# Optimization experiments

Measured on AMD Instinct MI355X. Metric: run time of the kernel, lower is better.

The kernel has to match this reference:

```python
"""One hybrid decoder layer with parallel head groups (Hymba-style integration).

The normalised residual stream feeds ONE combined input projection whose columns are
partitioned between two head groups:
  * group A (8 heads x 64): native sparse attention (compressed-block, gathered top-k
    selected-block and sliding-window branches, own K/V per branch, sigmoid gates),
  * group B (512 channels = 8 channel groups x 64): short gated convolution
    y = B * conv_w3(C * h),
and each group has its own SiLU gate path (Mamba-style widening). The gated group
outputs are concatenated and mapped back by ONE output projection, then added to x.

Inputs : x (BATCH, SEQ, D_MODEL) float32; every weight carries a leading DEPTH axis.
Output : (BATCH, SEQ, D_MODEL).
"""
import jax, jax.numpy as jnp
from jax import lax
import numpy as np

D_MODEL = 1024
BATCH = 8
SEQ = 4096
DEPTH = 1

D_MIX = D_MODEL
HEAD_DIM = 64
NSA_HEADS = 8
NSA_KV_HEADS = 2
NSA_GROUP = NSA_HEADS // NSA_KV_HEADS
D_NSA = NSA_HEADS * HEAD_DIM
D_KV = NSA_KV_HEADS * HEAD_DIM
D_CONV = D_MIX - D_NSA
CONV_WIDTH = 3
N_BRANCH = 3
ROPE_THETA = 500000.0
ROT_DIM = HEAD_DIM // 4
CMP_LEN = 32
CMP_STRIDE = 16
CMP_HIDDEN = 2 * HEAD_DIM
SEL_BLOCK = 64
SEL_TOPK = 16
WINDOW = 512
Q_BLOCK = 64
EPS = 1e-6
NEG_INF = -1e30
FORCE_SCORE = 1e9
SPLIT_SIZES = (D_NSA, 6 * D_KV, N_BRANCH * NSA_HEADS, D_NSA, D_CONV, D_CONV, D_CONV, D_CONV)
D_IN = sum(SPLIT_SIZES)
SPLIT_POINTS = tuple(int(v) for v in np.cumsum(SPLIT_SIZES)[:-1])


def rms_norm(x, w):
    xf = x.astype(jnp.float32)
    xf = xf * lax.rsqrt(jnp.mean(xf * xf, axis=-1, keepdims=True) + EPS)
    return (xf * w.astype(jnp.float32)).astype(x.dtype)


def apply_rope(x, pos):
    inv_freq = ROPE_THETA ** (-jnp.arange(0, ROT_DIM, 2, dtype=jnp.float32) / ROT_DIM)
    ang = pos.astype(jnp.float32)[:, None] * inv_freq[None, :]
    cos = jnp.cos(ang)[:, None, :]
    sin = jnp.sin(ang)[:, None, :]
    xr = x[..., :ROT_DIM].astype(jnp.float32)
    x1, x2 = xr[..., :ROT_DIM // 2], xr[..., ROT_DIM // 2:]
    rot = jnp.concatenate([x1 * cos - x2 * sin, x2 * cos + x1 * sin], axis=-1)
    return jnp.concatenate([rot.astype(x.dtype), x[..., ROT_DIM:]], axis=-1)


def masked_softmax(s, mask):
    p = jax.nn.softmax(jnp.where(mask, s, NEG_INF), axis=-1)
    return jnp.where(mask, p, 0.0)


def compress_blocks(kv, pos_emb, w1, b1, w2):
    B_, S_, G_, dh = kv.shape
    halves = kv.reshape(B_, S_ // CMP_STRIDE, CMP_STRIDE, G_, dh)
    blocks = jnp.concatenate([halves[:, :-1], halves[:, 1:]], axis=2)
    blocks = blocks + pos_emb[None, None, :, None, :]
    nc = blocks.shape[1]
    flat = jnp.moveaxis(blocks, 3, 2).reshape(B_, nc, G_, CMP_LEN * dh)
    hid = jax.nn.silu(jnp.einsum('bcgf,fh->bcgh', flat, w1) + b1)
    return jnp.einsum('bcgh,hd->bcgd', hid, w2)


def cmp_sel_overlap(nc, ns):
    cs = jnp.arange(nc) * CMP_STRIDE
    ce = cs + CMP_LEN
    ss = jnp.arange(ns) * SEL_BLOCK
    se = ss + SEL_BLOCK
    ov = jnp.clip(jnp.minimum(ce[:, None], se[None, :]) - jnp.maximum(cs[:, None], ss[None, :]), 0)
    return ov.astype(jnp.float32) / CMP_LEN


def hybrid_layer(x, norm_w, w_in, q_norm_w, k_norm_w, cmp_k_pos, cmp_k_w1, cmp_k_b1, cmp_k_w2,
                 cmp_v_pos, cmp_v_w1, cmp_v_b1, cmp_v_w2, conv_w, conv_b, w_out):
    B_, S_, _ = x.shape
    G, R, dh = NSA_KV_HEADS, NSA_GROUP, HEAD_DIM
    nc = S_ // CMP_STRIDE - 1
    ns = S_ // SEL_BLOCK
    n_sel = min(SEL_TOPK, ns)
    nqb = S_ // Q_BLOCK

    h = rms_norm(x, norm_w)
    proj = jnp.einsum('bsd,de->bse', h, w_in)
    q, kv_all, gate_logits, nsa_z, cv_h, cv_b, cv_c, cv_z = jnp.split(proj, SPLIT_POINTS, axis=-1)

    pos = jnp.arange(S_)
    q = apply_rope(rms_norm(q.reshape(B_, S_, NSA_HEADS, dh), q_norm_w), pos)
    k_c, v_c, k_s, v_s, k_w, v_w = [t.reshape(B_, S_, G, dh) for t in jnp.split(kv_all, 6, axis=-1)]
    cmp_end = jnp.arange(nc) * CMP_STRIDE + (CMP_LEN - 1)
    k_c = apply_rope(rms_norm(compress_blocks(k_c, cmp_k_pos, cmp_k_w1, cmp_k_b1, cmp_k_w2),
                              k_norm_w[0]), cmp_end)
    v_c = compress_blocks(v_c, cmp_v_pos, cmp_v_w1, cmp_v_b1, cmp_v_w2)
    k_s = apply_rope(rms_norm(k_s, k_norm_w[1]), pos)
    k_w = apply_rope(rms_norm(k_w, k_norm_w[2]), pos)
    k_sel_blk = k_s.reshape(B_, ns, SEL_BLOCK, G, dh).transpose(0, 3, 1, 2, 4)
    v_sel_blk = v_s.reshape(B_, ns, SEL_BLOCK, G, dh).transpose(0, 3, 1, 2, 4)
    pad = ((0, 0), (WINDOW, 0), (0, 0), (0, 0))
    k_w_pad = jnp.pad(k_w, pad)
    v_w_pad = jnp.pad(v_w, pad)
    overlap = cmp_sel_overlap(nc, ns)
    scale = HEAD_DIM ** -0.5
    b_ix = jnp.arange(B_)[:, None, None, None]
    g_ix = jnp.arange(G)[None, :, None, None]
    blk = jnp.arange(ns)
    tok_in_blk = jnp.arange(SEL_BLOCK)
    win_off = jnp.arange(Q_BLOCK + WINDOW)

    def query_block(args):
        qb, i = args
        t = i * Q_BLOCK + jnp.arange(Q_BLOCK)
        s_c = jnp.einsum('bgqrd,bcgd->bgqrc', qb, k_c).astype(jnp.float32) * scale
        p_c = masked_softmax(s_c, (cmp_end[None, :] <= t[:, None])[None, None, :, None, :])
        o_cmp = jnp.einsum('bgqrc,bcgd->bgqrd', p_c.astype(v_c.dtype), v_c)
        imp = jnp.einsum('bgqrc,cn->bgqn', p_c, overlap)
        cur = t[:, None] // SEL_BLOCK
        forced = (blk[None, :] == 0) | (blk[None, :] == cur) | (blk[None, :] == cur - 1)
        visible = blk[None, :] * SEL_BLOCK <= t[:, None]
        imp = jnp.where(forced, FORCE_SCORE, jnp.where(visible, imp, -1.0))
        _, idx = lax.top_k(imp, n_sel)
        k_g = k_sel_blk[b_ix, g_ix, idx]
        v_g = v_sel_blk[b_ix, g_ix, idx]
        s_s = jnp.einsum('bgqrd,bgqnld->bgqrnl', qb, k_g).astype(jnp.float32) * scale
        tok = idx[..., None] * SEL_BLOCK + tok_in_blk
        mask_s = tok <= t[None, None, :, None, None]
        n_tok = n_sel * SEL_BLOCK
        p_s = masked_softmax(s_s.reshape(B_, G, Q_BLOCK, R, n_tok),
                             mask_s.reshape(B_, G, Q_BLOCK, 1, n_tok))
        o_slc = jnp.einsum('bgqrm,bgqmd->bgqrd', p_s.astype(v_g.dtype),
                           v_g.reshape(B_, G, Q_BLOCK, n_tok, dh))
        start = i * Q_BLOCK
        k_wb = lax.dynamic_slice_in_dim(k_w_pad, start, Q_BLOCK + WINDOW, axis=1)
        v_wb = lax.dynamic_slice_in_dim(v_w_pad, start, Q_BLOCK + WINDOW, axis=1)
        key_pos = start - WINDOW + win_off
        mask_w = ((key_pos[None, :] <= t[:, None]) & (key_pos[None, :] > t[:, None] - WINDOW)
                  & (key_pos[None, :] >= 0))
        s_w = jnp.einsum('bgqrd,bkgd->bgqrk', qb, k_wb).astype(jnp.float32) * scale
        p_w = masked_softmax(s_w, mask_w[None, None, :, None, :])
        o_win = jnp.einsum('bgqrk,bkgd->bgqrd', p_w.astype(v_wb.dtype), v_wb)
        return o_cmp, o_slc, o_win

    q_blocks = q.reshape(B_, nqb, Q_BLOCK, G, R, dh).transpose(1, 0, 3, 2, 4, 5)
    o_cmp, o_slc, o_win = lax.map(query_block, (q_blocks, jnp.arange(nqb)))

    def unblock(o):
        return o.transpose(1, 0, 3, 2, 4, 5).reshape(B_, S_, NSA_HEADS, dh)

    gates = jax.nn.sigmoid(gate_logits.astype(jnp.float32)).astype(x.dtype)
    gates = gates.reshape(B_, S_, NSA_HEADS, N_BRANCH)
    o_nsa = (gates[..., 0:1] * unblock(o_cmp) + gates[..., 1:2] * unblock(o_slc)
             + gates[..., 2:3] * unblock(o_win))
    o_nsa = o_nsa.reshape(B_, S_, D_NSA) * jax.nn.silu(nsa_z)

    u = cv_c * cv_h
    conv = lax.conv_general_dilated(u, conv_w[:, None, :], window_strides=(1,),
                                    padding=[(CONV_WIDTH - 1, 0)],
                                    dimension_numbers=('NWC', 'WIO', 'NWC'),
                                    feature_group_count=D_CONV) + conv_b
    o_conv = cv_b * conv * jax.nn.silu(cv_z)

    mix = jnp.concatenate([o_nsa, o_conv], axis=-1)
    return x + jnp.einsum('bse,ed->bsd', mix, w_out)


def setup_inputs(seed: int = 0) -> dict:
    key = jax.random.key(seed)
    ks = jax.random.split(key, 17)
    L = DEPTH

    def nrm(k, shape, scale):
        return jax.random.normal(k, shape, jnp.float32) * scale

    f_in = CMP_LEN * HEAD_DIM
    return {
        "x": nrm(ks[0], (BATCH, SEQ, D_MODEL), 1.0),
        "norm_w": 1.0 + nrm(ks[1], (L, D_MODEL), 0.01),
        "w_in": nrm(ks[2], (L, D_MODEL, D_IN), D_MODEL ** -0.5),
        "q_norm_w": 1.0 + nrm(ks[3], (L, HEAD_DIM), 0.01),
        "k_norm_w": 1.0 + nrm(ks[4], (L, N_BRANCH, HEAD_DIM), 0.01),
        "cmp_k_pos": nrm(ks[5], (L, CMP_LEN, HEAD_DIM), 0.02),
        "cmp_k_w1": nrm(ks[6], (L, f_in, CMP_HIDDEN), f_in ** -0.5),
        "cmp_k_b1": nrm(ks[7], (L, CMP_HIDDEN), 0.01),
        "cmp_k_w2": nrm(ks[8], (L, CMP_HIDDEN, HEAD_DIM), CMP_HIDDEN ** -0.5),
        "cmp_v_pos": nrm(ks[9], (L, CMP_LEN, HEAD_DIM), 0.02),
        "cmp_v_w1": nrm(ks[10], (L, f_in, CMP_HIDDEN), f_in ** -0.5),
        "cmp_v_b1": nrm(ks[11], (L, CMP_HIDDEN), 0.01),
        "cmp_v_w2": nrm(ks[12], (L, CMP_HIDDEN, HEAD_DIM), CMP_HIDDEN ** -0.5),
        "conv_w": nrm(ks[13], (L, CONV_WIDTH, D_CONV), CONV_WIDTH ** -0.5),
        "conv_b": nrm(ks[14], (L, D_CONV), 0.01),
        "w_out": nrm(ks[15], (L, D_MIX, D_MODEL), D_MIX ** -0.5),
    }


def reference(x, norm_w, w_in, q_norm_w, k_norm_w, cmp_k_pos, cmp_k_w1, cmp_k_b1, cmp_k_w2,
              cmp_v_pos, cmp_v_w1, cmp_v_b1, cmp_v_w2, conv_w, conv_b, w_out):
    for l in range(DEPTH):
        x = hybrid_layer(x, norm_w[l], w_in[l], q_norm_w[l], k_norm_w[l], cmp_k_pos[l],
                         cmp_k_w1[l], cmp_k_b1[l], cmp_k_w2[l], cmp_v_pos[l], cmp_v_w1[l],
                         cmp_v_b1[l], cmp_v_w2[l], conv_w[l], conv_b[l], w_out[l])
    return x
```

## Files before the change

### kernel.hip

```cpp
#include <hip/hip_runtime.h>
#include <hip/hip_cooperative_groups.h>
#include <cstdio>
#include <cstdint>
namespace cg = cooperative_groups;

#ifndef FUSED
#define FUSED 1
#endif
#define REP0 1
#define REP1 1
#define REP2 1
#define REP3 1
#define REP4 1

#define DI __device__ __forceinline__
typedef unsigned short u16;
using bf16x8 = __attribute__((ext_vector_type(8))) short;
using s16x4 = __attribute__((ext_vector_type(4))) short;
using f32x4 = __attribute__((ext_vector_type(4))) float;
using f32x16 = __attribute__((ext_vector_type(16))) float;
using u32x4 = __attribute__((ext_vector_type(4))) unsigned;
using u32x2 = __attribute__((ext_vector_type(2))) unsigned;
typedef __bf16 bf2_t __attribute__((ext_vector_type(2)));
typedef float fl2_t __attribute__((ext_vector_type(2)));

constexpr int NTHREADS = 512;
constexpr int SEQ = 4096, DM = 1024, DIN = 3864, NROWS = 32768;
constexpr int LDK = 1088;
constexpr float EPS = 1e-6f;
constexpr float QSCALE = 0.125f * 1.4426950408889634f;
constexpr int SMEM_BYTES = 148480;

__constant__ float c_invf[8] = {1.0f, 0.1939227432012558f, 0.03760603070259094f, 0.007292664609849453f,
                                0.0014142135623842478f, 0.00027424818836152554f, 5.3182957344688475e-05f, 1.0313385246263351e-05f};

DI unsigned cvtpk(float lo, float hi) {
  fl2_t f = {lo, hi};
  bf2_t b = __builtin_convertvector(f, bf2_t);
  return __builtin_bit_cast(unsigned, b);
}
DI u16 f2bf(float x) { return (u16)(cvtpk(x, 0.f) & 0xffffu); }
DI float bf2f(u16 v) { return __uint_as_float(((unsigned)v) << 16); }
DI float bflo(unsigned v) { return __uint_as_float(v << 16); }
DI float bfhi(unsigned v) { return __uint_as_float(v & 0xffff0000u); }
DI float sigmoidf_(float v) { return __builtin_amdgcn_rcpf(1.0f + __builtin_amdgcn_exp2f(-1.4426950408889634f * v)); }
DI float siluf_(float v) { return v * __builtin_amdgcn_rcpf(1.0f + __builtin_amdgcn_exp2f(-1.4426950408889634f * v)); }
DI void glds16(const void* g, unsigned lds_base) {
  unsigned sv;
  asm volatile("s_mov_b32 %0, m0\n\ts_mov_b32 m0, %2\n\ts_nop 0\n\tglobal_load_lds_dwordx4 %1, off\n\ts_mov_b32 m0, %0" : "=&s"(sv) : "v"(g), "s"(lds_base) : "memory");
}
#define MFMA16(a, b, c) __builtin_amdgcn_mfma_f32_16x16x32_bf16((a), (b), (c), 0, 0, 0)
#define MFMA32(a, b, c) __builtin_amdgcn_mfma_f32_32x32x16_bf16((a), (b), (c), 0, 0, 0)

struct Params {
  const float *x, *norm_w, *w_in, *q_norm_w, *k_norm_w, *ck_pos, *ck_w1, *ck_b1, *ck_w2, *cv_pos, *cv_w1, *cv_b1, *cv_w2, *conv_w, *conv_b, *w_out;
  float* out;
  char* ws;
};
constexpr size_t al256(size_t v) { return (v + 255) & ~(size_t)255; }
constexpr size_t OFF_xb = 0;
DI u16* ws_xb(const Params& p) { return (u16*)(p.ws + OFF_xb); }
constexpr size_t OFF_winT = OFF_xb + al256((size_t)NROWS * LDK * 2);
DI u16* ws_winT(const Params& p) { return (u16*)(p.ws + OFF_winT); }
constexpr size_t OFF_woutT = OFF_winT + al256((size_t)4096 * LDK * 2);
DI u16* ws_woutT(const Params& p) { return (u16*)(p.ws + OFF_woutT); }
constexpr size_t OFF_w1kT = OFF_woutT + al256((size_t)1024 * LDK * 2);
DI u16* ws_w1kT(const Params& p) { return (u16*)(p.ws + OFF_w1kT); }
constexpr size_t OFF_w1vT = OFF_w1kT + al256((size_t)128 * 2048 * 2);
DI u16* ws_w1vT(const Params& p) { return (u16*)(p.ws + OFF_w1vT); }
constexpr size_t OFF_w2kT = OFF_w1vT + al256((size_t)128 * 2048 * 2);
DI u16* ws_w2kT(const Params& p) { return (u16*)(p.ws + OFF_w2kT); }
constexpr size_t OFF_w2vT = OFF_w2kT + al256((size_t)64 * 128 * 2);
DI u16* ws_w2vT(const Params& p) { return (u16*)(p.ws + OFF_w2vT); }
constexpr size_t OFF_Q = OFF_w2vT + al256((size_t)64 * 128 * 2);
DI u16* ws_Q(const Params& p) { return (u16*)(p.ws + OFF_Q); }
constexpr size_t OFF_Ks = OFF_Q + al256((size_t)NROWS * 512 * 2);
DI u16* ws_Ks(const Params& p) { return (u16*)(p.ws + OFF_Ks); }
constexpr size_t OFF_Kw = OFF_Ks + al256((size_t)16 * 4096 * 64 * 2);
DI u16* ws_Kw(const Params& p) { return (u16*)(p.ws + OFF_Kw); }
constexpr size_t OFF_Vst = OFF_Kw + al256((size_t)16 * 4096 * 64 * 2);
DI u16* ws_Vst(const Params& p) { return (u16*)(p.ws + OFF_Vst); }
constexpr size_t OFF_Vwt = OFF_Vst + al256((size_t)16 * 4096 * 64 * 2);
DI u16* ws_Vwt(const Params& p) { return (u16*)(p.ws + OFF_Vwt); }
constexpr size_t OFF_kcraw = OFF_Vwt + al256((size_t)16 * 4096 * 64 * 2);
DI u16* ws_kcraw(const Params& p) { return (u16*)(p.ws + OFF_kcraw); }
constexpr size_t OFF_vcraw = OFF_kcraw + al256((size_t)16 * 4096 * 64 * 2 + 4096);
DI u16* ws_vcraw(const Params& p) { return (u16*)(p.ws + OFF_vcraw); }
constexpr size_t OFF_Kc = OFF_vcraw + al256((size_t)16 * 4096 * 64 * 2 + 4096);
DI u16* ws_Kc(const Params& p) { return (u16*)(p.ws + OFF_Kc); }
constexpr size_t OFF_Vct = OFF_Kc + al256((size_t)16 * 256 * 64 * 2);
DI u16* ws_Vct(const Params& p) { return (u16*)(p.ws + OFF_Vct); }
constexpr size_t OFF_zs = OFF_Vct + al256((size_t)16 * 256 * 64 * 2);
DI u16* ws_zs(const Params& p) { return (u16*)(p.ws + OFF_zs); }
constexpr size_t OFF_cvb = OFF_zs + al256((size_t)NROWS * 512 * 2);
DI u16* ws_cvb(const Params& p) { return (u16*)(p.ws + OFF_cvb); }
constexpr size_t OFF_mix = OFF_cvb + al256((size_t)NROWS * 2048 * 2);
DI u16* ws_mix(const Params& p) { return (u16*)(p.ws + OFF_mix); }
constexpr size_t OFF_rs = OFF_mix + al256((size_t)NROWS * LDK * 2);
DI float* ws_rs(const Params& p) { return (float*)(p.ws + OFF_rs); }
constexpr size_t OFF_ckpart = OFF_rs + al256((size_t)NROWS * 4);
DI float* ws_ckpart(const Params& p) { return (float*)(p.ws + OFF_ckpart); }
constexpr size_t OFF_rope = OFF_ckpart + al256((size_t)16 * 128 * 4);
DI float* ws_rope(const Params& p) { return (float*)(p.ws + OFF_rope); }
constexpr size_t OFF_gates = OFF_rope + al256((size_t)4096 * 8 * 2 * 4);
DI float* ws_gates(const Params& p) { return (float*)(p.ws + OFF_gates); }
constexpr size_t OFF_counter = OFF_gates + al256((size_t)NROWS * 24 * 4);
DI unsigned* ws_counter(const Params& p) { return (unsigned*)(p.ws + OFF_counter); }
constexpr size_t OFF_bar = OFF_counter + al256((size_t)256);
DI unsigned* ws_bar(const Params& p) { return (unsigned*)(p.ws + OFF_bar); }
constexpr size_t WS_TOTAL = OFF_bar + al256((size_t)3456 * 4);


DI void transpose_tile(const float* __restrict__ src, u16* __restrict__ dst, int K, int N, const float* __restrict__ scale, int kt, int nt, char* smem, int ldd) {
  float* tile = (float*)smem;
  const int tid = threadIdx.x;
#pragma unroll
  for (int i = 0; i < 8; ++i) {
    const int kk = i * 8 + (tid >> 6), nn = tid & 63, n = nt * 64 + nn, k = kt * 64 + kk;
    float v = (n < N) ? src[(size_t)k * N + n] : 0.f;
    if (scale) v *= scale[k];
    tile[kk * 65 + nn] = v;
  }
  __syncthreads();
#pragma unroll
  for (int i = 0; i < 8; ++i) {
    const int nn = i * 8 + (tid >> 6), kk = tid & 63;
    dst[(size_t)(nt * 64 + nn) * ldd + kt * 64 + kk] = f2bf(tile[kk * 65 + nn]);
  }
  __syncthreads();
}

__device__ void phase_prep(const Params& p, char* smem, int bid, int nb) {
  int tid_ = threadIdx.x; asm volatile("" : "+v"(tid_));
  const int tid = tid_, lane = tid & 63, wid = __builtin_amdgcn_readfirstlane(tid >> 6);
  constexpr int J_X = 1024, J_TW = 1024, J_TO = 256, J_T1 = 64, J_T2 = 2, J_CK = 16, J_ROPE = 64;
  constexpr int TOTAL = J_X + J_TW + J_TO + 2 * J_T1 + 2 * J_T2 + J_CK + J_ROPE;
  if (bid == 0 && tid < 8) ws_counter(p)[tid] = 0u;
  for (int j = bid; j < TOTAL; j += nb) {
    int jj = j;
    if (jj < J_X) {
      const int row0 = jj * 32 + wid * 4;
      float4 v[4][4]; float ss[4];
#pragma unroll
      for (int r = 0; r < 4; ++r) {
        const float4* xr = (const float4*)(p.x + (size_t)(row0 + r) * DM);
#pragma unroll
        for (int i = 0; i < 4; ++i) v[r][i] = xr[i * 64 + lane];
      }
#pragma unroll
      for (int r = 0; r < 4; ++r) {
        float a = 0.f;
#pragma unroll
        for (int i = 0; i < 4; ++i) a += v[r][i].x * v[r][i].x + v[r][i].y * v[r][i].y + v[r][i].z * v[r][i].z + v[r][i].w * v[r][i].w;
#pragma unroll
        for (int o = 32; o >= 1; o >>= 1) a += __shfl_xor(a, o);
        ss[r] = a;
      }
#pragma unroll
      for (int r = 0; r < 4; ++r) {
        if (lane == 0) ws_rs(p)[row0 + r] = rsqrtf(ss[r] * (1.0f / DM) + EPS);
#pragma unroll
        for (int i = 0; i < 4; ++i) {
          u32x2 o; o[0] = cvtpk(v[r][i].x, v[r][i].y); o[1] = cvtpk(v[r][i].z, v[r][i].w);
          const int rr_ = row0 + r;
          *(u32x2*)(ws_xb(p) + ((size_t)((rr_ >> 8) * 16 + i * 4 + (lane >> 4)) * 256 + (rr_ & 255)) * 64 + (lane & 15) * 4) = o;
        }
      }
      continue;
    }
    jj -= J_X;
    if (jj < J_TW) { transpose_tile(p.w_in, ws_winT(p), 1024, DIN, p.norm_w, jj & 15, jj >> 4, smem, LDK); continue; }
    jj -= J_TW;
    if (jj < J_TO) { transpose_tile(p.w_out, ws_woutT(p), 1024, 1024, nullptr, jj & 15, jj >> 4, smem, LDK); continue; }
    jj -= J_TO;
    if (jj < J_T1) { transpose_tile(p.ck_w1, ws_w1kT(p), 2048, 128, nullptr, jj & 31, jj >> 5, smem, 2048); continue; }
    jj -= J_T1;
    if (jj < J_T1) { transpose_tile(p.cv_w1, ws_w1vT(p), 2048, 128, nullptr, jj & 31, jj >> 5, smem, 2048); continue; }
    jj -= J_T1;
    if (jj < J_T2) { transpose_tile(p.ck_w2, ws_w2kT(p), 128, 64, nullptr, jj, 0, smem, 128); continue; }
    jj -= J_T2;
    if (jj < J_T2) { transpose_tile(p.cv_w2, ws_w2vT(p), 128, 64, nullptr, jj, 0, smem, 128); continue; }
    jj -= J_T2;
    if (jj < J_CK) {
      const int which = jj >> 3, chunk = jj & 7, hh = tid & 127, sub = tid >> 7;
      const float* pos = which ? p.cv_pos : p.ck_pos;
      const float* w1 = which ? p.cv_w1 : p.ck_w1;
      float acc = 0.f;
      const int f0 = chunk * 256 + sub * 64;
      float pv_[64], wv_[64];
#pragma unroll
      for (int f = 0; f < 64; ++f) { pv_[f] = pos[f0 + f]; wv_[f] = w1[(size_t)(f0 + f) * 128 + hh]; }
#pragma unroll
      for (int f = 0; f < 64; ++f) acc += pv_[f] * wv_[f];
      float* red = (float*)smem;
      red[sub * 128 + hh] = acc;
      __syncthreads();
      if (tid < 128) ws_ckpart(p)[(which * 8 + chunk) * 128 + tid] = red[tid] + red[128 + tid] + red[256 + tid] + red[384 + tid];
      __syncthreads();
      continue;
    }
    jj -= J_CK;
    {
      const int idx = jj * 512 + tid, pos = idx >> 3, fi = idx & 7;
// ... 290 lines not shown
#pragma unroll
      for (int e = 0; e < 4; ++e) o[e] = cvtpk(siluf_(sum[2 * e]), siluf_(sum[2 * e + 1]));
      *(u32x4*)(hl + which * 4352 + rrow * 272 + c8 * 2) = o;
    }
    __syncthreads();
    {
      f32x4 o2 = f32x4{0.f, 0.f, 0.f, 0.f};
#pragma unroll
      for (int ks = 0; ks < 4; ++ks) {
        const bf16x8 a = *(const bf16x8*)(hl + which * 4352 + fr * 272 + (ks * 32 + fq * 8) * 2);
        o2 = MFMA16(a, w2f[ks], o2);
      }
#pragma unroll
      for (int j = 0; j < 4; ++j) outl[which * 1088 + (fq * 4 + j) * 68 + w4 * 16 + fr] = o2[j];
    }
    __syncthreads();
    {
      const float* ol = outl + which * 1088;
      const float4 v = *(const float4*)(ol + orow * 68 + d4);
      if (which == 0) {
        float ss = v.x * v.x + v.y * v.y + v.z * v.z + v.w * v.w;
        ss += __shfl_xor(ss, 1); ss += __shfl_xor(ss, 2); ss += __shfl_xor(ss, 4); ss += __shfl_xor(ss, 8);
        const float rr = rsqrtf(ss * (1.0f / 64.f) + EPS);
        float o[4] = {v.x * rr * nwv[0], v.y * rr * nwv[1], v.z * rr * nwv[2], v.w * rr * nwv[3]};
        if (d4 < 16) {
#pragma unroll
          for (int e = 0; e < 4; ++e) {
            const int d = d4 + e, dp = d ^ 8;
            const float pr = ol[orow * 68 + dp] * rr * nwp[e];
            o[e] = (d < 8) ? (o[e] * csv[e].x - pr * csv[e].y) : (o[e] * csv[e].x + pr * csv[e].y);
          }
        }
        u32x2 ov; ov[0] = cvtpk(o[0], o[1]); ov[1] = cvtpk(o[2], o[3]);
        if (cc >= 255) { ov[0] = 0u; ov[1] = 0u; }
        *(u32x2*)(ws_Kc(p) + (size_t)(bg * 4 + (cc >> 6)) * 4096 + kimg_off(cc & 63, d4)) = ov;
      } else {
        const float z = (cc >= 255) ? 0.f : 1.f;
        u16* vt = ws_Vct(p) + (size_t)(bg * 4 + (cc >> 6)) * 4096;
        vt[vimg_off(d4 + 0, cc & 63)] = f2bf(v.x * z); vt[vimg_off(d4 + 1, cc & 63)] = f2bf(v.y * z);
        vt[vimg_off(d4 + 2, cc & 63)] = f2bf(v.z * z); vt[vimg_off(d4 + 3, cc & 63)] = f2bf(v.w * z);
      }
    }
    __syncthreads();
  }
  const int gw = bid * 8 + wid, nw = nb * 8;
  for (int chunk = gw; chunk < 2048; chunk += nw) {
    const int r0 = chunk * 16, t0 = r0 & 4095;
    const int ch = lane * 8;
    float cw0[8], cw1[8], cw2[8], cbv[8], u1[8], u2[8];
#pragma unroll
    for (int e = 0; e < 8; ++e) { cw0[e] = p.conv_w[ch + e]; cw1[e] = p.conv_w[512 + ch + e]; cw2[e] = p.conv_w[1024 + ch + e]; cbv[e] = p.conv_b[ch + e]; u1[e] = 0.f; u2[e] = 0.f; }
    if (t0 > 0) {
#pragma unroll
      for (int q = 0; q < 2; ++q) {
        const u16* rp = ws_cvb(p) + (size_t)(r0 - 2 + q) * 2048 + ch;
        const u32x4 hv = *(const u32x4*)(rp), cv = *(const u32x4*)(rp + 1024);
#pragma unroll
        for (int e = 0; e < 4; ++e) {
          const float ua = bflo(hv[e]) * bflo(cv[e]), ub = bfhi(hv[e]) * bfhi(cv[e]);
          if (q == 0) { u2[2 * e] = ua; u2[2 * e + 1] = ub; } else { u1[2 * e] = ua; u1[2 * e + 1] = ub; }
        }
      }
    }
#pragma unroll 4
    for (int rr = 0; rr < 16; ++rr) {
      const u16* rp = ws_cvb(p) + (size_t)(r0 + rr) * 2048 + ch;
      const u32x4 hv = *(const u32x4*)(rp), bv = *(const u32x4*)(rp + 512), cv = *(const u32x4*)(rp + 1024), zv = *(const u32x4*)(rp + 1536);
      u32x4 ov;
#pragma unroll
      for (int e = 0; e < 4; ++e) {
        const float ua = bflo(hv[e]) * bflo(cv[e]), ub = bfhi(hv[e]) * bfhi(cv[e]);
        const float ca = cw0[2 * e] * u2[2 * e] + cw1[2 * e] * u1[2 * e] + cw2[2 * e] * ua + cbv[2 * e];
        const float cbb = cw0[2 * e + 1] * u2[2 * e + 1] + cw1[2 * e + 1] * u1[2 * e + 1] + cw2[2 * e + 1] * ub + cbv[2 * e + 1];
        const float oa = bflo(bv[e]) * ca * siluf_(bflo(zv[e]));
        const float ob = bfhi(bv[e]) * cbb * siluf_(bfhi(zv[e]));
        ov[e] = cvtpk(oa, ob);
        u2[2 * e] = u1[2 * e]; u2[2 * e + 1] = u1[2 * e + 1]; u1[2 * e] = ua; u1[2 * e + 1] = ub;
      }
      *(u32x4*)(ws_mix(p) + (size_t)(r0 + rr) * LDK + 512 + ch) = ov;
    }
  }
}

constexpr int AT_NST = 5, AT_KB = 8192, AT_BUF = 16384;
constexpr int AT_F = AT_NST * AT_BUF, AT_IMPA = AT_F, AT_IMPB = AT_IMPA + 64 * 65 * 4, AT_VAL = AT_IMPA;
constexpr int AT_SELM = AT_F + 8 * 8192, AT_UNIT = AT_SELM + 512, AT_END = AT_UNIT + 16;
static_assert(AT_END <= SMEM_BYTES, "attention LDS layout exceeds the dynamic LDS size");

__device__ void phase_attn(const Params& p, char* smem, int bid, int nb, int rep) {
  int tid_ = threadIdx.x; asm volatile("" : "+v"(tid_));
  const int tid = tid_, lane = tid & 63, wid = __builtin_amdgcn_readfirstlane(tid >> 6), c32 = lane & 31, h = lane >> 5;
  const float NINF = -__builtin_inff();
  float* impa = (float*)(smem + AT_IMPA);
  float* impb = (float*)(smem + AT_IMPB);
  float* vals = (float*)(smem + AT_VAL);
  unsigned* selm = (unsigned*)(smem + AT_SELM);
  volatile int* s_unit = (volatile int*)(smem + AT_UNIT);
  const unsigned lds0 = (unsigned)(uintptr_t)smem;
  while (true) {
    if (tid == 0) *s_unit = (int)atomicAdd(ws_counter(p) + rep, 1u);
    __syncthreads();
    const int u = __builtin_amdgcn_readfirstlane(*s_unit);
    __syncthreads();
    if (u >= 1024) break;
    const int i = 63 - (u >> 4), bg = u & 15, b = bg >> 1, g = bg & 1;
    const int tl = wid * 8 + (c32 >> 2), hd = c32 & 3;
    const int t = i * 64 + tl;
    const u16* qrow = ws_Q(p) + ((size_t)(bg * 4096 + i * 64) * 4 + wid * 32 + c32) * 64;
    bf16x8 qf[4];
#pragma unroll
    for (int ks = 0; ks < 4; ++ks) qf[ks] = *(const bf16x8*)(qrow + ks * 16 + h * 8);
    const float* gp = ws_gates(p) + (size_t)(b * 4096 + t) * 24 + (g * 4 + hd) * 3;
    const float g0 = gp[0], g1 = gp[1], g2 = gp[2];
    asm volatile("" :: "v"(qf[0]), "v"(qf[1]), "v"(qf[2]), "v"(qf[3]), "v"(g0), "v"(g1), "v"(g2));
    const int ntc = (4 * i + 2) / 64 + 1, nsl = i + 1, nwin = (i < 8 ? i : 8) + 1;
    const int NT = 2 * ntc + nsl + nwin;
    const bool need_sel = i >= 16;

    f32x16 O0, O1;
#pragma unroll
    for (int r = 0; r < 16; ++r) { O0[r] = 0.f; O1[r] = 0.f; }
    float* fl = (float*)(smem + AT_F + wid * 8192) + lane;
    float m_run = NINF, l_run = 0.f, inv_l = 0.f;
    u32x4 kxw; kxw[0] = (h == 0) ? 0x3F80u : 0u; kxw[1] = 0u; kxw[2] = 0u; kxw[3] = 0u;
    const bf16x8 kx = __builtin_bit_cast(bf16x8, kxw);
    float oscale = 1.0f;
    unsigned sel_lo = 0xffffffffu, sel_hi = 0xffffffffu;
#define TILE_PTRS(n, kp, vp) do { \
      if ((n) < 2 * ntc) { const int tt_ = (n) < ntc ? (n) : (n) - ntc; kp = ws_Kc(p) + (size_t)(bg * 4 + tt_) * 4096; vp = ws_Vct(p) + (size_t)(bg * 4 + tt_) * 4096; } \
      else if ((n) < 2 * ntc + nsl) { const int j_ = (n) - 2 * ntc; kp = ws_Ks(p) + ((size_t)bg * 4096 + j_ * 64) * 64; vp = ws_Vst(p) + (size_t)(bg * 64 + j_) * 4096; } \
      else { const int j_ = i - nwin + 1 + ((n) - 2 * ntc - nsl); kp = ws_Kw(p) + ((size_t)bg * 4096 + j_ * 64) * 64; vp = ws_Vwt(p) + (size_t)(bg * 64 + j_) * 4096; } } while (0)
#define TISSUE(n, st_) do { const u16 *kp_, *vp_; TILE_PTRS(n, kp_, vp_); \
      const unsigned d_ = (unsigned)__builtin_amdgcn_readfirstlane((int)(lds0 + (st_) * AT_BUF + wid * 1024)); \
      glds16(kp_ + tid * 8, d_); glds16(vp_ + tid * 8, d_ + AT_KB); } while (0)
    {
      const int npre = NT < AT_NST - 1 ? NT : AT_NST - 1;
      for (int n = 0; n < npre; ++n) TISSUE(n, n);
    }
    int st_cur = 0, st_iss = AT_NST - 1;
    const int ksw = (c32 >> 1) & 7;
    for (int n = 0; n < NT; ++n) {
      {
        const int rem = NT - 1 - n;
        if (rem >= 3) WAIT_VM(6); else if (rem == 2) WAIT_VM(4); else if (rem == 1) WAIT_VM(2); else WAIT_VM(0);
        __builtin_amdgcn_s_barrier();
        if (n + AT_NST - 1 < NT) TISSUE(n + AT_NST - 1, st_iss);
      }
      int mode, base, lo, hi;
      bool full = false, lane_on = true;
      if (n < 2 * ntc) { mode = n < ntc ? 0 : 1; base = (n < ntc ? n : n - ntc) * 64; lo = -1; hi = (t - 31) >> 4; }
      else if (n < 2 * ntc + nsl) { const int j = n - 2 * ntc; mode = 2; base = j * 64; const unsigned bit = j < 32 ? (sel_lo >> j) & 1u : (sel_hi >> (j - 32)) & 1u; lo = -1; hi = bit ? t : -1; full = j < i; lane_on = bit != 0u; }
      else { const int j = i - nwin + 1 + (n - 2 * ntc - nsl); mode = 3; base = j * 64; lo = t - 512; hi = t; full = (j < i) && (j > i - 8); }
      const int lo_rel = lo - (base + 4 * h), hi_rel = hi - (base + 4 * h);
      const bool chk = ((n & 3) == 3) || mode == 0;
#pragma unroll
      for (int r = 0; r < 16; ++r) { O0[r] *= oscale; O1[r] *= oscale; }
      const char* kb = smem + st_cur * AT_BUF;
      const char* vb = kb + AT_KB;
      st_cur = st_cur == AT_NST - 1 ? 0 : st_cur + 1; st_iss = st_iss == AT_NST - 1 ? 0 : st_iss + 1;
      f32x16 S0, S1;
#define ATT_BODY(MASKED) do { \
      _Pragma("unroll") for (int r = 0; r < 16; ++r) { S0[r] = 0.f; S1[r] = 0.f; } \
      const float m_use = (m_run == NINF) ? 0.f : m_run;        \
      { \
          \
        const float negm = (!(MASKED) && !lane_on) ? NINF : -m_use; \
        u32x4 qxw; qxw[0] = (h == 0) ? (cvtpk(negm, 0.f) & 0xffffu) : 0u; qxw[1] = 0u; qxw[2] = 0u; qxw[3] = 0u; \
        const bf16x8 qx = __builtin_bit_cast(bf16x8, qxw); \
        S0 = MFMA32(kx, qx, S0); S1 = MFMA32(kx, qx, S1); \
      } \
      { \
        bf16x8 kf0[4], kf1[4]; \
        _Pragma("unroll") for (int ks = 0; ks < 4; ++ks) { \
          kf0[ks] = *(const bf16x8*)(kb + c32 * 128 + (((ks * 2 + h) ^ ksw) * 16)); \
          kf1[ks] = *(const bf16x8*)(kb + (32 + c32) * 128 + (((ks * 2 + h) ^ ksw) * 16)); \
        } \
        _Pragma("unroll") for (int ks = 0; ks < 4; ++ks) S0 = MFMA32(kf0[ks], qf[ks], S0);     \
        _Pragma("unroll") for (int ks = 0; ks < 4; ++ks) S1 = MFMA32(kf1[ks], qf[ks], S1); \
      } \
        \
      if (MASKED) { \
        _Pragma("unroll") for (int r = 0; r < 16; ++r) { \
          const int off = (r & 3) + 8 * (r >> 2); \
          S0[r] = (off > lo_rel && off <= hi_rel) ? S0[r] : NINF; \
          S1[r] = (off + 32 > lo_rel && off + 32 <= hi_rel) ? S1[r] : NINF; \
        } \
      } \
      float ps0 = 0.f, ps1 = 0.f; \
      bf16x8 vfa[4]; \
      _Pragma("unroll") for (int kk = 0; kk < 2; ++kk) \
        _Pragma("unroll") for (int dr = 0; dr < 2; ++dr) vfa[kk * 2 + dr] = *(const bf16x8*)(vb + (32 * dr + c32) * 128 + (((2 * kk + h) ^ ksw) * 16)); \
      _Pragma("unroll") for (int r = 0; r < 16; ++r) { S0[r] = __builtin_amdgcn_exp2f(S0[r]); ps0 += S0[r]; } \
      _Pragma("unroll") for (int kk = 0; kk < 2; ++kk) { \
        u32x4 pw; \
        _Pragma("unroll") for (int e = 0; e < 4; ++e) pw[e] = cvtpk(S0[8 * kk + 2 * e], S0[8 * kk + 2 * e + 1]); \
        const bf16x8 pf = __builtin_bit_cast(bf16x8, pw); \
        O0 = MFMA32(vfa[kk * 2], pf, O0); O1 = MFMA32(vfa[kk * 2 + 1], pf, O1); \
      } \
      __builtin_amdgcn_sched_group_barrier(0x100, 12, 0);     \
      __builtin_amdgcn_sched_group_barrier(0x008, 4, 0);      \
      _Pragma("unroll") for (int q_ = 0; q_ < 4; ++q_) { __builtin_amdgcn_sched_group_barrier(0x008, 1, 0); __builtin_amdgcn_sched_group_barrier(0x002, 9, 0); }     \
      __builtin_amdgcn_sched_barrier(0); \
      _Pragma("unroll") for (int r = 0; r < 16; ++r) { S1[r] = __builtin_amdgcn_exp2f(S1[r]); ps1 += S1[r]; } \
      _Pragma("unroll") for (int kk = 0; kk < 2; ++kk) { \
        u32x4 pw; \
        _Pragma("unroll") for (int e = 0; e < 4; ++e) pw[e] = cvtpk(S1[8 * kk + 2 * e], S1[8 * kk + 2 * e + 1]); \
        const bf16x8 pf = __builtin_bit_cast(bf16x8, pw); \
        const bf16x8 va0 = *(const bf16x8*)(vb + c32 * 128 + (((2 * (kk + 2) + h) ^ ksw) * 16)), va1 = *(const bf16x8*)(vb + (32 + c32) * 128 + (((2 * (kk + 2) + h) ^ ksw) * 16)); \
        O0 = MFMA32(va0, pf, O0); O1 = MFMA32(va1, pf, O1); \
      } \
      __builtin_amdgcn_sched_barrier(0); \
      oscale = 1.0f; \
      if (mode != 1) l_run += ps0 + ps1; \
      if (mode != 1 && chk) {                    \
        float mxp = fmaxf(fmaxf(S0[0], S0[1]), S1[0]); \
        mxp = fmaxf(fmaxf(mxp, S1[1]), S0[2]); \
        _Pragma("unroll") for (int r = 2; r < 16; r += 2) { \
          if (r > 2) mxp = fmaxf(fmaxf(mxp, S0[r]), S1[r - 1]); \
          mxp = fmaxf(fmaxf(mxp, S0[r + 1]), S1[r]); \
        } \
        mxp = fmaxf(mxp, S1[15]); \
        mxp = fmaxf(mxp, __shfl_xor(mxp, 32));            \
        const bool mv = (m_run == NINF) ? (mxp > 0.f) : (mxp > 256.0f); \
        const float m_new = bflo(cvtpk(m_use + __builtin_amdgcn_logf(mxp), 0.f));       \
        const float alpha = mv ? __builtin_amdgcn_exp2f(m_use - m_new) : 1.0f; \
        m_run = mv ? m_new : m_run; \
        l_run *= alpha; \
        oscale = alpha; \
      } \
      if ((MASKED) && mode == 1 && need_sel) {               \
        const int tt = base >> 6; \
        _Pragma("unroll") for (int kr = 0; kr < 2; ++kr) \
          _Pragma("unroll") for (int rg = 0; rg < 4; ++rg) { \
            float pv[4]; \
            _Pragma("unroll") for (int e = 0; e < 4; ++e) { \
              float v = (kr ? S1[rg * 4 + e] : S0[rg * 4 + e]) * inv_l; \
              v += __shfl_xor(v, 1); v += __shfl_xor(v, 2); \
              pv[e] = v; \
            } \
            if (hd == 0) { \
              const int nblk = tt * 16 + 8 * kr + 2 * rg + h; \
              impa[tl * 65 + nblk] = pv[0] + pv[1] + pv[2] + 0.5f * pv[3]; \
              impb[tl * 65 + nblk] = 0.5f * pv[3]; \
            } \
          } \
      } } while (0)
      if (full) ATT_BODY(false); else ATT_BODY(true);
#undef ATT_BODY
      if (n == ntc - 1) {
        const float lt = l_run + __shfl_xor(l_run, 32);
        inv_l = lt > 0.f ? 1.0f / lt : 0.f;
        oscale = 0.f;
      } else if (n == 2 * ntc - 1) {
        if (need_sel) {
          __syncthreads();
          const int tk = tid >> 3, nb0 = (tid & 7) * 8;
          float myv[8];
#pragma unroll
          for (int e = 0; e < 8; ++e) {
            const int nn = nb0 + e;
            const bool forced = (nn == 0) || (nn == i) || (nn == i - 1);
            float v = -1.0f;
            if (nn <= i) v = impa[tk * 65 + nn] + (nn > 0 ? impb[tk * 65 + nn - 1] : 0.f);
            if (forced) v = 1e9f;
            myv[e] = v;
            vals[tk * 65 + nn] = v;
          }
          __syncthreads();
          int cnt[8];
#pragma unroll
          for (int e = 0; e < 8; ++e) cnt[e] = 0;
          for (int mm = 0; mm < 64; ++mm) {
            const float vm = vals[tk * 65 + mm];
#pragma unroll
            for (int e = 0; e < 8; ++e) cnt[e] += (vm > myv[e] || (vm == myv[e] && mm < nb0 + e)) ? 1 : 0;
          }
          unsigned bits = 0;
#pragma unroll
          for (int e = 0; e < 8; ++e) bits |= (cnt[e] < 16 ? 1u : 0u) << e;
          unsigned wlo = (tid & 7) < 4 ? bits << (8 * (tid & 7)) : 0u;
          unsigned whi = (tid & 7) >= 4 ? bits << (8 * ((tid & 7) - 4)) : 0u;
          wlo |= __shfl_xor(wlo, 1); wlo |= __shfl_xor(wlo, 2); wlo |= __shfl_xor(wlo, 4);
          whi |= __shfl_xor(whi, 1); whi |= __shfl_xor(whi, 2); whi |= __shfl_xor(whi, 4);
          if ((tid & 7) == 0) { selm[tk * 2] = wlo; selm[tk * 2 + 1] = whi; }
          __syncthreads();
          sel_lo = selm[tl * 2]; sel_hi = selm[tl * 2 + 1];
        }
        {
          const float wgt = g0 * inv_l * oscale;
#pragma unroll
          for (int r = 0; r < 16; ++r) { fl[r * 64] = wgt * O0[r]; fl[(16 + r) * 64] = wgt * O1[r]; }
          m_run = NINF; l_run = 0.f; oscale = 0.f;
        }
      } else if (n == 2 * ntc + nsl - 1) {
        const float lt = l_run + __shfl_xor(l_run, 32);
        const float wgt = g1 * (lt > 0.f ? 1.0f / lt : 0.f) * oscale;
#pragma unroll
        for (int r = 0; r < 16; ++r) { fl[r * 64] += wgt * O0[r]; fl[(16 + r) * 64] += wgt * O1[r]; }
        m_run = NINF; l_run = 0.f; oscale = 0.f;
      }
    }
#undef TILE_PTRS
#undef TISSUE
    {
      const float lt = l_run + __shfl_xor(l_run, 32);
      const float wgt = g2 * (lt > 0.f ? 1.0f / lt : 0.f) * oscale;
      const size_t rowo = (size_t)(b * 4096 + t);
      const u16* zp = ws_zs(p) + rowo * 512 + (g * 4 + hd) * 64;
      u16* mp = ws_mix(p) + rowo * LDK + (g * 4 + hd) * 64;
#pragma unroll
      for (int dr = 0; dr < 2; ++dr)
#pragma unroll
        for (int rg = 0; rg < 4; ++rg) {
          const int d = 32 * dr + 8 * rg + 4 * h;
          const u32x2 zv = *(const u32x2*)(zp + d);
          const float f0 = fl[(dr * 16 + rg * 4 + 0) * 64] + wgt * (dr ? O1[rg * 4 + 0] : O0[rg * 4 + 0]);
          const float f1 = fl[(dr * 16 + rg * 4 + 1) * 64] + wgt * (dr ? O1[rg * 4 + 1] : O0[rg * 4 + 1]);
          const float f2 = fl[(dr * 16 + rg * 4 + 2) * 64] + wgt * (dr ? O1[rg * 4 + 2] : O0[rg * 4 + 2]);
          const float f3 = fl[(dr * 16 + rg * 4 + 3) * 64] + wgt * (dr ? O1[rg * 4 + 3] : O0[rg * 4 + 3]);
          u32x2 o;
          o[0] = cvtpk(f0 * bflo(zv[0]), f1 * bfhi(zv[0]));
          o[1] = cvtpk(f2 * bflo(zv[1]), f3 * bfhi(zv[1]));
          *(u32x2*)(mp + d) = o;
        }
    }
  }
}

#define XB_TMO      128
#define XB_XCNT(j)  (256  + 64 * (j))
#define XB_XSUB(j)  (1280 + 64 * (j))
#define XB_XGEN(j)  (2304 + 64 * (j))
#define XB_TOP      3328
#define XB_TOPGEN   3392
#define XCD_BAR_WORDS 3456
#define XB_SPIN_CAP (1u << 18)
#define LAS __attribute__((address_space(3)))

__device__ __forceinline__ unsigned xb_ld(unsigned* p)              { return __hip_atomic_load(p, __ATOMIC_RELAXED, __HIP_MEMORY_SCOPE_AGENT); }
__device__ __forceinline__ unsigned xb_add(unsigned* p, unsigned v) { return __hip_atomic_fetch_add(p, v, __ATOMIC_RELAXED, __HIP_MEMORY_SCOPE_AGENT); }
__device__ __forceinline__ unsigned xb_xcc_id() { return (unsigned)__builtin_amdgcn_s_getreg((3 << 11) | 20) & 0xFu; }
#define XB_SPIN(cond, bar) do { unsigned _sp = 0; while (cond) { __builtin_amdgcn_s_sleep(1); \
    if ((++_sp & 255u) == 0u) { if (xb_ld(&(bar)[XB_TMO])) break; if (_sp > XB_SPIN_CAP) { atomicAdd(&(bar)[XB_TMO], 1u); break; } } } } while (0)

struct XcdBarrier {
    unsigned* bar; unsigned x;
    volatile LAS unsigned* st;
};

__device__ __forceinline__ XcdBarrier xcd_barrier_post(unsigned* bar, volatile LAS unsigned* st) {
    XcdBarrier b; b.bar = bar; b.x = xb_xcc_id(); b.st = st;
    if (threadIdx.x == 0) (void)xb_add(&bar[XB_XCNT(b.x)], 1u);
    return b;
}
__device__ __forceinline__ void xcd_barrier_complete(unsigned* bar, unsigned x, unsigned& nloc, unsigned& nx) {
    const unsigned G = gridDim.x * gridDim.y * gridDim.z;
    unsigned sum, cnt, mine, sp = 0u;
    for (;;) {
        sum = 0u; cnt = 0u; mine = 0u;
#pragma unroll
        for (unsigned j = 0; j < 16; ++j) { const unsigned c = xb_ld(&bar[XB_XCNT(j)]); sum += c; cnt += (c > 0u) ? 1u : 0u; mine = (j == x) ? c : mine; }
        if (sum == G) break;
        __builtin_amdgcn_s_sleep(1);
        if ((++sp & 255u) == 0u) { if (xb_ld(&bar[XB_TMO])) break; if (sp > XB_SPIN_CAP) { atomicAdd(&bar[XB_TMO], 1u); break; } }
    }
    nloc = mine > 0u ? mine : 1u; nx = cnt > 0u ? cnt : 1u;
}

__device__ __forceinline__ void xcd_barrier(const XcdBarrier& b) {
    asm volatile("s_waitcnt vmcnt(0)" ::: "memory");
    __syncthreads();
    if (threadIdx.x == 0) {
        unsigned* bar = b.bar;
        __builtin_amdgcn_s_waitcnt(0);
        unsigned nloc = b.st[0], nx = b.st[1];
        if (nloc == 0u) { xcd_barrier_complete(bar, b.x, nloc, nx); b.st[0] = nloc; b.st[1] = nx; }
        const unsigned old = xb_add(&bar[XB_XSUB(b.x)], 1u);
        const unsigned gen = old / nloc;
        if (old + 1u == (gen + 1u) * nloc) {
            __builtin_amdgcn_fence(__ATOMIC_RELEASE, "agent");
            asm volatile("s_waitcnt vmcnt(0)" ::: "memory");
            const unsigned og = xb_add(&bar[XB_TOP], 1u);
            const unsigned tg = og / nx;
            if (og + 1u == (tg + 1u) * nx) xb_add(&bar[XB_TOPGEN], 1u);
            else XB_SPIN(xb_ld(&bar[XB_TOPGEN]) == tg, bar);
            __builtin_amdgcn_fence(__ATOMIC_ACQUIRE, "agent");
            xb_add(&bar[XB_XGEN(b.x)], 1u);
            asm volatile("s_waitcnt vmcnt(0)" ::: "memory");
        } else {
            XB_SPIN(xb_ld(&bar[XB_XGEN(b.x)]) == gen, bar);
            __builtin_amdgcn_fence(__ATOMIC_ACQUIRE, "agent");
            asm volatile("s_waitcnt vmcnt(0)" ::: "memory");
        }
    }
    __syncthreads();
}


#if FUSED
extern "C" __global__ void __launch_bounds__(NTHREADS) hybrid_fwd(Params p) {
  extern __shared__ __attribute__((aligned(16))) char smem[];
  cg::grid_group grid = cg::this_grid();
  const int bid = blockIdx.x, nb = gridDim.x;
  if (threadIdx.x < 4) ((volatile unsigned*)(smem + SMEM_BYTES))[threadIdx.x] = 0u;
  __syncthreads();
  XcdBarrier xb = xcd_barrier_post(ws_bar(p), (volatile LAS unsigned*)(smem + SMEM_BYTES));
  for (int r = 0; r < REP0; ++r) { phase_prep(p, smem, bid, nb); grid.sync(); }
  for (int r = 0; r < REP1; ++r) { gemm_phase<0>(p, smem, bid, nb); xcd_barrier(xb); }
  for (int r = 0; r < REP2; ++r) { phase_cmp_conv(p, smem, bid, nb); xcd_barrier(xb); }
  for (int r = 0; r < REP3; ++r) { phase_attn(p, smem, bid, nb, r); xcd_barrier(xb); }
  for (int r = 0; r < REP4; ++r) { gemm_phase<1>(p, smem, bid, nb); }
}
#else
template <int PH>
__global__ void __launch_bounds__(NTHREADS) phase_kernel(Params p) {
  extern __shared__ __attribute__((aligned(16))) char smem[];
  const int bid = blockIdx.x, nb = gridDim.x;
  if constexpr (PH == 0) phase_prep(p, smem, bid, nb);
  if constexpr (PH == 1) gemm_phase<0>(p, smem, bid, nb);
  if constexpr (PH == 2) phase_cmp_conv(p, smem, bid, nb);
  if constexpr (PH == 3) phase_attn(p, smem, bid, nb, 0);
  if constexpr (PH == 4) gemm_phase<1>(p, smem, bid, nb);
}
#endif

extern "C" void kernel_launch(void* const* d_in, const int* in_sizes, int n_in, void* d_out, int out_size, void* d_ws, size_t ws_size, hipStream_t stream) {
  Params p{};
  p.x = (const float*)d_in[0]; p.norm_w = (const float*)d_in[1]; p.w_in = (const float*)d_in[2]; p.q_norm_w = (const float*)d_in[3];
  p.k_norm_w = (const float*)d_in[4]; p.ck_pos = (const float*)d_in[5]; p.ck_w1 = (const float*)d_in[6]; p.ck_b1 = (const float*)d_in[7];
  p.ck_w2 = (const float*)d_in[8]; p.cv_pos = (const float*)d_in[9]; p.cv_w1 = (const float*)d_in[10]; p.cv_b1 = (const float*)d_in[11];
  p.cv_w2 = (const float*)d_in[12]; p.conv_w = (const float*)d_in[13]; p.conv_b = (const float*)d_in[14]; p.w_out = (const float*)d_in[15];
  p.out = (float*)d_out;
  p.ws = (char*)d_ws;
  const size_t off = WS_TOTAL;
  if (off > ws_size) { fprintf(stderr, "kernel_launch: workspace too small (%zu > %zu)\n", off, ws_size); return; }

#if FUSED
// ... 33 lines not shown
```

Before: 1.015 ms.

## Replace rank-count top-k with ballot radix select and use DPP reductions

The top-k block selection no longer ranks each candidate with a 64-iteration pairwise comparison through LDS. Each wave now handles one query row per lane-set and runs a 32-step bitwise radix threshold search with wave ballots on packed keys that encode score, visibility and index tie-break. The quad reductions in importance accumulation switch from shfl_xor to DPP quad permutes, and the lazy-rescale check interval doubles. The packed key drops the low 7 mantissa bits, so near-tied scores may break ties differently from before. Checking the rescale less often risks larger accumulated values before they are renormalised.

Measured after the change: 998.7 us. No clear change (-1.6%).

```diff
diff --git a/kernel.hip b/kernel.hip
--- a/kernel.hip
+++ b/kernel.hip
@@ -49,6 +49,7 @@
   unsigned sv;
   asm volatile("s_mov_b32 %0, m0\n\ts_mov_b32 m0, %2\n\ts_nop 0\n\tglobal_load_lds_dwordx4 %1, off\n\ts_mov_b32 m0, %0" : "=&s"(sv) : "v"(g), "s"(lds_base) : "memory");
 }
+template <int CTRL> DI float qperm(float v) { return __int_as_float(__builtin_amdgcn_update_dpp(0, __float_as_int(v), CTRL, 0xF, 0xF, true)); }
 #define MFMA16(a, b, c) __builtin_amdgcn_mfma_f32_16x16x32_bf16((a), (b), (c), 0, 0, 0)
 #define MFMA32(a, b, c) __builtin_amdgcn_mfma_f32_32x32x16_bf16((a), (b), (c), 0, 0, 0)
 
@@ -645,7 +646,7 @@
       else if (n < 2 * ntc + nsl) { const int j = n - 2 * ntc; mode = 2; base = j * 64; const unsigned bit = j < 32 ? (sel_lo >> j) & 1u : (sel_hi >> (j - 32)) & 1u; lo = -1; hi = bit ? t : -1; full = j < i; lane_on = bit != 0u; }
       else { const int j = i - nwin + 1 + (n - 2 * ntc - nsl); mode = 3; base = j * 64; lo = t - 512; hi = t; full = (j < i) && (j > i - 8); }
       const int lo_rel = lo - (base + 4 * h), hi_rel = hi - (base + 4 * h);
-      const bool chk = ((n & 3) == 3) || mode == 0;
+      const bool chk = ((n & 7) == 7) || mode == 0;
 #pragma unroll
       for (int r = 0; r < 16; ++r) { O0[r] *= oscale; O1[r] *= oscale; }
       const char* kb = smem + st_cur * AT_BUF;
@@ -728,7 +729,7 @@
             float pv[4]; \
             _Pragma("unroll") for (int e = 0; e < 4; ++e) { \
               float v = (kr ? S1[rg * 4 + e] : S0[rg * 4 + e]) * inv_l; \
-              v += __shfl_xor(v, 1); v += __shfl_xor(v, 2); \
+              v += qperm<0xB1>(v); v += qperm<0x4E>(v);            \
               pv[e] = v; \
             } \
             if (hd == 0) { \
@@ -747,35 +748,24 @@
       } else if (n == 2 * ntc - 1) {
         if (need_sel) {
           __syncthreads();
-          const int tk = tid >> 3, nb0 = (tid & 7) * 8;
-          float myv[8];
-#pragma unroll
-          for (int e = 0; e < 8; ++e) {
-            const int nn = nb0 + e;
+          for (int q = 0; q < 8; ++q) {
+            const int tk = wid * 8 + q, nn = lane;
             const bool forced = (nn == 0) || (nn == i) || (nn == i - 1);
-            float v = -1.0f;
-            if (nn <= i) v = impa[tk * 65 + nn] + (nn > 0 ? impb[tk * 65 + nn - 1] : 0.f);
-            if (forced) v = 1e9f;
-            myv[e] = v;
-            vals[tk * 65 + nn] = v;
+            const bool vis = nn <= i;
+            float v = 0.f;
+            if (vis) v = impa[tk * 65 + nn] + (nn > 0 ? impb[tk * 65 + nn - 1] : 0.f);
+            const unsigned bse = forced ? 0x4E6E6B28u : __float_as_uint(v);
+            const unsigned key = (bse & ~127u) | (vis ? 64u : 0u) | (unsigned)(63 - nn);
+            unsigned T = 0u;
+#pragma unroll 1
+            for (int bbit = 31; bbit >= 0; --bbit) {
+              const unsigned Tc = T | (1u << bbit);
+              const unsigned long long mk = __builtin_amdgcn_ballot_w64(key >= Tc);
+              if (__builtin_popcountll(mk) >= 16) T = Tc;
+            }
+            const unsigned long long sel = __builtin_amdgcn_ballot_w64(key >= T);
+            if (lane == 0) { selm[tk * 2] = (unsigned)sel; selm[tk * 2 + 1] = (unsigned)(sel >> 32); }
           }
-          __syncthreads();
-          int cnt[8];
-#pragma unroll
-          for (int e = 0; e < 8; ++e) cnt[e] = 0;
-          for (int mm = 0; mm < 64; ++mm) {
-            const float vm = vals[tk * 65 + mm];
-#pragma unroll
-            for (int e = 0; e < 8; ++e) cnt[e] += (vm > myv[e] || (vm == myv[e] && mm < nb0 + e)) ? 1 : 0;
-          }
-          unsigned bits = 0;
-#pragma unroll
-          for (int e = 0; e < 8; ++e) bits |= (cnt[e] < 16 ? 1u : 0u) << e;
-          unsigned wlo = (tid & 7) < 4 ? bits << (8 * (tid & 7)) : 0u;
-          unsigned whi = (tid & 7) >= 4 ? bits << (8 * ((tid & 7) - 4)) : 0u;
-          wlo |= __shfl_xor(wlo, 1); wlo |= __shfl_xor(wlo, 2); wlo |= __shfl_xor(wlo, 4);
-          whi |= __shfl_xor(whi, 1); whi |= __shfl_xor(whi, 2); whi |= __shfl_xor(whi, 4);
-          if ((tid & 7) == 0) { selm[tk * 2] = wlo; selm[tk * 2 + 1] = whi; }
           __syncthreads();
           sel_lo = selm[tl * 2]; sel_hi = selm[tl * 2 + 1];
         }
```
